# Optimization experiments

Measured on AMD Instinct MI355X. Metric: run time of the kernel, lower is better.

## Reference

```python
import math
import jax, jax.numpy as jnp
from jax import lax

D_MODEL = 1024
BATCH = 32
SEQ = 256
DEPTH = 2
DEC_BATCH = 8
DEC_SEQ = 1024
PAST_LEN = 256

GRID_W = 64
HEAD_DIM = 64
N_Q_HEADS = 8
N_KV_HEADS = 2
Q_PER_KV = N_Q_HEADS // N_KV_HEADS
ATTN_WIDTH = N_Q_HEADS * HEAD_DIM
KV_WIDTH = N_KV_HEADS * HEAD_DIM
FOURIER_WIDTH = D_MODEL // 4
FOURIER_GROUPS = 4
FOURIER_GROUP_DIM = FOURIER_WIDTH // FOURIER_GROUPS
HYENA_WIDTH = D_MODEL // 4
HYENA_ORDER = 2
HYENA_PROJ = (HYENA_ORDER + 1) * HYENA_WIDTH
SHORT_CONV = 3
HYENA_EMB_DIM = 33
HYENA_BANDS = (HYENA_EMB_DIM - 1) // 2
HYENA_FILTER_WIDTH = 64
HYENA_MIN_DECAY = 3.07
HYENA_MAX_DECAY = 15.35
MIX_WIDTH = FOURIER_WIDTH + HYENA_WIDTH + ATTN_WIDTH
IN_WIDTH = FOURIER_WIDTH + HYENA_PROJ + ATTN_WIDTH + 2 * KV_WIDTH
WINDOW = 128
BLOCK = 128
ROPE_BASE = 10000.0
D_FF = 2816
N_SUB = 3
RMS_EPS = 1e-6


F32 = jnp.float32


def rmsnorm(x, g):
    xf = x.astype(F32)
    y = xf * lax.rsqrt(jnp.mean(xf * xf, axis=-1, keepdims=True) + RMS_EPS)
    return (y * g.astype(F32)).astype(x.dtype)


def modulation(cvec, w, b):
    m = jax.nn.silu(cvec) @ w + b
    return m.reshape(m.shape[0], 1, N_SUB, 3, D_MODEL)


def swiglu(h, wg, wu, wd):
    return (jax.nn.silu(h @ wg) * (h @ wu)) @ wd


def fourier_mix(u):
    b, n, _ = u.shape
    uf = u.astype(F32).reshape(b, n, FOURIER_GROUPS, FOURIER_GROUP_DIM)
    y = jnp.fft.fft2(uf, axes=(1, 3), norm='ortho').real
    return y.reshape(b, n, FOURIER_WIDTH).astype(u.dtype)


def short_conv(x, w):
    n = x.shape[1]
    pad = SHORT_CONV // 2
    xp = jnp.pad(x, ((0, 0), (pad, pad), (0, 0)))
    return sum(xp[:, i:i + n] * w[i] for i in range(SHORT_CONV))


def hyena_filters(n, w1, b1, w2, b2, w3, freq, decay):
    d = jnp.arange(n, dtype=F32)
    t = jnp.linspace(0.0, 1.0, n, dtype=F32)[:, None]
    f = jnp.linspace(1e-4, HYENA_BANDS - 1, HYENA_BANDS, dtype=F32)
    ang = (2.0 * math.pi / n) * d[:, None] * f[None, :]
    feats = jnp.concatenate([t, jnp.cos(ang), -jnp.sin(ang)], axis=-1)
    fr = freq.astype(F32)
    h = jnp.sin(fr * (feats @ w1.astype(F32) + b1.astype(F32)))
    h = jnp.sin(fr * (h @ w2.astype(F32) + b2.astype(F32)))
    h = (h @ w3.astype(F32)).reshape(n, 2, HYENA_ORDER, HYENA_WIDTH)
    window = jnp.exp(-t[:, :, None] * jnp.abs(decay.astype(F32))[None])
    h = h * window[:, None]
    fwd, bwd = h[:, 0], h[:, 1]
    return jnp.concatenate([fwd, jnp.zeros_like(fwd[:1]), bwd[:0:-1]], axis=0)


def fft_long_conv(u, k, bias):
    n = u.shape[1]
    uf = jnp.fft.rfft(u.astype(F32), n=2 * n, axis=1)
    kf = jnp.fft.rfft(k, n=2 * n, axis=0)
    y = jnp.fft.irfft(uf * kf[None], n=2 * n, axis=1)[:, :n] / (2 * n)
    return (y + u.astype(F32) * bias.astype(F32)).astype(u.dtype)


def hyena_mix(u, conv_w, w1, b1, w2, b2, w3, freq, decay, bias):
    z = short_conv(u, conv_w)
    v, g1, g2 = jnp.split(z, HYENA_ORDER + 1, axis=-1)
    k = hyena_filters(u.shape[1], w1, b1, w2, b2, w3, freq, decay)
    z = g1 * fft_long_conv(v, k[:, 0], bias[0])
    return g2 * fft_long_conv(z, k[:, 1], bias[1])


def rope_half(x, ang):
    c = jnp.cos(ang)[None, :, None, :]
    s = jnp.sin(ang)[None, :, None, :]
    x1, x2 = jnp.split(x.astype(F32), 2, axis=-1)
    return jnp.concatenate([x1 * c - x2 * s, x2 * c + x1 * s], axis=-1)


def axial_rope(x):
    n = x.shape[1]
    rows = n // GRID_W
    row = jnp.repeat(jnp.arange(rows, dtype=F32), GRID_W)
    col = jnp.tile(jnp.arange(GRID_W, dtype=F32), rows)
    half = HEAD_DIM // 2
    inv = ROPE_BASE ** (-jnp.arange(0, half, 2, dtype=F32) / half)
    xr, xc = jnp.split(x, 2, axis=-1)
    out = jnp.concatenate([rope_half(xr, row[:, None] * inv[None]),
                           rope_half(xc, col[:, None] * inv[None])], axis=-1)
    return out.astype(x.dtype)


def latent_attention(q, k, v, ck, cv, sink):
    b, n = q.shape[:2]
    nb = n // BLOCK
    c_len = ck.shape[1]
    scale = HEAD_DIM ** -0.5
    qb = q.reshape(b, nb, BLOCK, N_KV_HEADS, Q_PER_KV, HEAD_DIM)
    pad = ((0, 0), (BLOCK, BLOCK), (0, 0), (0, 0))
    kb = jnp.pad(k, pad).reshape(b, nb + 2, BLOCK, N_KV_HEADS, HEAD_DIM)
    vb = jnp.pad(v, pad).reshape(b, nb + 2, BLOCK, N_KV_HEADS, HEAD_DIM)
    band = lambda t: jnp.concatenate([t[:, :-2], t[:, 1:-1], t[:, 2:]], axis=2)
    kband, vband = band(kb), band(vb)
    qi = jnp.arange(BLOCK)
    kj = jnp.arange(3 * BLOCK)
    blk = jnp.arange(nb)
    rel = kj[None, :] - BLOCK - qi[:, None]
    kpos = (blk[:, None] - 1) * BLOCK + kj[None, :]
    valid = (jnp.abs(rel) <= WINDOW)[None] & ((kpos >= 0) & (kpos < n))[:, None, :]
    s_loc = jnp.einsum('bnqhgd,bnshd->bnhgqs', qb, kband, preferred_element_type=F32) * scale
    s_loc = jnp.where(valid[None, :, None, None], s_loc, -jnp.inf)
    s_ctx = jnp.einsum('bnqhgd,bchd->bnhgqc', qb, ck, preferred_element_type=F32) * scale
    s_sink = jnp.broadcast_to(sink.astype(F32).reshape(N_KV_HEADS, Q_PER_KV)[None, None, :, :, None, None],
                              s_loc.shape[:-1] + (1,))
    p = jax.nn.softmax(jnp.concatenate([s_loc, s_ctx, s_sink], axis=-1), axis=-1)
    s_w = 3 * BLOCK
    o = (jnp.einsum('bnhgqs,bnshd->bnqhgd', p[..., :s_w].astype(v.dtype), vband)
         + jnp.einsum('bnhgqc,bchd->bnqhgd', p[..., s_w:s_w + c_len].astype(cv.dtype), cv))
    return o.reshape(b, n, ATTN_WIDTH)


def context_attention(q, k, v, sink):
    b, c_len = q.shape[:2]
    nq = c_len // BLOCK
    scale = HEAD_DIM ** -0.5
    qb = q.reshape(b, nq, BLOCK, N_KV_HEADS, Q_PER_KV, HEAD_DIM).transpose(1, 0, 2, 3, 4, 5)
    sink_col = sink.astype(F32).reshape(N_KV_HEADS, Q_PER_KV)

    def one_block(qblk):
        s = jnp.einsum('bqhgd,bchd->bhgqc', qblk, k, preferred_element_type=F32) * scale
        s_sink = jnp.broadcast_to(sink_col[None, :, :, None, None], s.shape[:-1] + (1,))
        p = jax.nn.softmax(jnp.concatenate([s, s_sink], axis=-1), axis=-1)[..., :c_len]
        return jnp.einsum('bhgqc,bchd->bqhgd', p.astype(v.dtype), v)

    o = lax.map(one_block, qb)
    return o.transpose(1, 0, 2, 3, 4, 5).reshape(b, c_len, ATTN_WIDTH)


def trunk_layer(x, m, latent, ctx_k, ctx_v, g, wg, wu, wd, w_in, w_out, conv_w,
                f_w1, f_b1, f_w2, f_b2, f_w3, f_freq, decay, hbias, sink):
    b, n, _ = x.shape
    h = rmsnorm(x, g[0]) * (1 + m[:, :, 0, 1]) + m[:, :, 0, 0]
    x = x + 0.5 * m[:, :, 0, 2] * rmsnorm(swiglu(h, wg[0], wu[0], wd[0]), g[1])
    h = rmsnorm(x, g[2]) * (1 + m[:, :, 1, 1]) + m[:, :, 1, 0]
    p = h @ w_in
    o1 = FOURIER_WIDTH
    o2 = o1 + HYENA_PROJ
    o3 = o2 + ATTN_WIDTH
    o4 = o3 + KV_WIDTH
    y_f = fourier_mix(p[..., :o1])
    y_h = hyena_mix(p[..., o1:o2], conv_w, f_w1, f_b1, f_w2, f_b2, f_w3, f_freq, decay, hbias)
    q = p[..., o2:o3].reshape(b, n, N_Q_HEADS, HEAD_DIM)
    k = p[..., o3:o4].reshape(b, n, N_KV_HEADS, HEAD_DIM)
    v = p[..., o4:].reshape(b, n, N_KV_HEADS, HEAD_DIM)
    if latent:
        y_a = latent_attention(axial_rope(q), axial_rope(k), v, ctx_k, ctx_v, sink)
    else:
        y_a = context_attention(q, k, v, sink)
    y = jnp.concatenate([y_f, y_h, y_a], axis=-1) @ w_out
    x = x + m[:, :, 1, 2] * rmsnorm(y, g[3])
    h = rmsnorm(x, g[4]) * (1 + m[:, :, 2, 1]) + m[:, :, 2, 0]
    x = x + 0.5 * m[:, :, 2, 2] * rmsnorm(swiglu(h, wg[1], wu[1], wd[1]), g[5])
    return x, k, v


def setup_inputs(seed: int = 0) -> dict:
    key = jax.random.key(seed)
    ks = jax.random.split(key, 24)
    nrm = lambda k, shape, s: jax.random.normal(k, shape, F32) * s
    kv_cache_shape = (DEC_BATCH, DEPTH, PAST_LEN, N_KV_HEADS, HEAD_DIM)
    return {
        'x_prompt': nrm(ks[0], (BATCH, SEQ, D_MODEL), 1.0),
        'x_sample': nrm(ks[1], (DEC_BATCH, DEC_SEQ, D_MODEL), 1.0),
        'cache_k': nrm(ks[2], kv_cache_shape, 1.0),
        'cache_v': nrm(ks[3], kv_cache_shape, 1.0),
        'c': nrm(ks[4], (DEC_BATCH, D_MODEL), 1.0),
        'c_ctx': nrm(ks[5], (D_MODEL,), 1.0),
        'w_mod': nrm(ks[6], (DEPTH, D_MODEL, 3 * N_SUB * D_MODEL), 0.5 * D_MODEL ** -0.5),
        'b_mod': nrm(ks[7], (DEPTH, 3 * N_SUB * D_MODEL), 0.02),
        'norm_g': 1.0 + nrm(ks[8], (DEPTH, 2 * N_SUB, D_MODEL), 0.05),
        'ffn_w_gate': nrm(ks[9], (DEPTH, 2, D_MODEL, D_FF), D_MODEL ** -0.5),
        'ffn_w_up': nrm(ks[10], (DEPTH, 2, D_MODEL, D_FF), D_MODEL ** -0.5),
        'ffn_w_down': nrm(ks[11], (DEPTH, 2, D_FF, D_MODEL), D_FF ** -0.5),
        'w_in': nrm(ks[12], (DEPTH, D_MODEL, IN_WIDTH), D_MODEL ** -0.5),
        'w_out': nrm(ks[13], (DEPTH, MIX_WIDTH, D_MODEL), MIX_WIDTH ** -0.5),
        'hyena_conv_w': nrm(ks[14], (DEPTH, SHORT_CONV, HYENA_PROJ), SHORT_CONV ** -0.5),
        'hyena_f_w1': nrm(ks[15], (DEPTH, HYENA_EMB_DIM, HYENA_FILTER_WIDTH), HYENA_EMB_DIM ** -0.5),
# ... rest of the reference not shown
```

## Files before the change

kernel.hip:

```cpp
#include <hip/hip_runtime.h>
#include <hip/hip_cooperative_groups.h>
#include <cstdio>
namespace cg = cooperative_groups;

#define LAS __attribute__((address_space(3)))
#ifndef DUP_PA
#define DUP_PA 1
#endif
#ifndef DUP_PB
#define DUP_PB 1
#endif
#ifndef DUP_PC
#define DUP_PC 1
#endif
#ifndef DUP_PD
#define DUP_PD 1
#endif
#ifndef DUP_HY
#define DUP_HY 1
#endif
#ifndef DUP_AT
#define DUP_AT 1
#endif
#ifndef DUP_GEMM
#define DUP_GEMM 1
#endif
#ifndef DUP_MIX
#define DUP_MIX 1
#endif
#ifndef DUP_PREP
#define DUP_PREP 1
#endif
#ifndef DUP_SYNC
#define DUP_SYNC 1
#endif
#define GSYNC() do { for (int _s = 0; _s < DUP_SYNC; ++_s) xcd_barrier(xb); } while (0)
typedef unsigned short bf16_t;
typedef short bf16x8 __attribute__((ext_vector_type(8)));
// ... 221 lines not shown
            for (int b = 0; b < 2; ++b)
#pragma unroll
                for (int m = 0; m < 4; ++m)
#pragma unroll
                    for (int n = 0; n < 2; ++n) acc[a][b][m][n] = (f32x4){0.f, 0.f, 0.f, 0.f};
        cur = nxt; cA = nA; cB = nB; ++ui;
    }
    PG8_WAIT_V(0);
    if (wr == 0) PG8_BAR;
    PG8_BAR;
#undef PG8_SA
#undef PG8_SB
#undef PG8_STAGE
#undef PG8_LDA
#undef PG8_LDB
#undef PG8_MMA
#undef PG8_WAIT_V
#undef PG8_WAIT_L
#undef PG8_BAR
#undef PG8_SCHED
}
}

struct EpiSwiglu {
    bf16_t* O;
    __device__ __forceinline__ void operator()(const f32x4 (&acc)[2][2][4][2], const pg8::Unit& u, int wr, int wc, int fr, int fq) const {
        const int row0 = u.pm * 256 + wr * 64 + fr, col0 = u.pn * 128 + wc * 32 + 8 * fq;
#pragma unroll
        for (int ai = 0; ai < 2; ++ai)
#pragma unroll
            for (int m = 0; m < 4; ++m) {
                bf16_t* rowp = O + (size_t)(row0 + ai * 128 + m * 16) * DFF + col0;
                const f32x4 g0 = acc[ai][0][m][0], g1 = acc[ai][0][m][1], u0 = acc[ai][1][m][0], u1 = acc[ai][1][m][1];
                u32x4 w;
                w.x = cvt_pk_bf16(silu_f(g0[0]) * u0[0], silu_f(g0[1]) * u0[1]); w.y = cvt_pk_bf16(silu_f(g0[2]) * u0[2], silu_f(g0[3]) * u0[3]);
                w.z = cvt_pk_bf16(silu_f(g1[0]) * u1[0], silu_f(g1[1]) * u1[1]); w.w = cvt_pk_bf16(silu_f(g1[2]) * u1[2], silu_f(g1[3]) * u1[3]);
                *(u32x4*)rowp = w;
            }
    }
};
struct EpiYssq {
    bf16_t* Y; float* ssq;
    __device__ __forceinline__ void operator()(const f32x4 (&acc)[2][2][4][2], const pg8::Unit& u, int wr, int wc, int fr, int fq) const {
        const int row0 = u.pm * 256 + wr * 64 + fr, col0 = u.pn * 256 + wc * 32 + 8 * fq;
#pragma unroll
        for (int ai = 0; ai < 2; ++ai)
#pragma unroll
            for (int m = 0; m < 4; ++m) {
                const int row = row0 + ai * 128 + m * 16;
                bf16_t* rowp = Y + (size_t)row * D + col0;
                float s = 0.f;
#pragma unroll
                for (int bj = 0; bj < 2; ++bj) {
                    const f32x4 v0 = acc[ai][bj][m][0], v1 = acc[ai][bj][m][1];
                    s += v0[0] * v0[0] + v0[1] * v0[1] + v0[2] * v0[2] + v0[3] * v0[3] + v1[0] * v1[0] + v1[1] * v1[1] + v1[2] * v1[2] + v1[3] * v1[3];
                    u32x4 w; w.x = cvt_pk_bf16(v0[0], v0[1]); w.y = cvt_pk_bf16(v0[2], v0[3]); w.z = cvt_pk_bf16(v1[0], v1[1]); w.w = cvt_pk_bf16(v1[2], v1[3]);
                    *(u32x4*)(rowp + bj * 128) = w;
                }
                s += __shfl_xor(s, 16); s += __shfl_xor(s, 32);
                if (fq == 0) ssq[(size_t)row * 16 + u.pn * 4 + wc] = s;
            }
    }
};
struct EpiWin {
    bf16_t* ZT; bf16_t* HT; bf16_t* QB; bf16_t* KB; bf16_t* VB; const float* rope; float* newk; float* newv; int layer;
    __device__ __forceinline__ void operator()(const f32x4 (&acc)[2][2][4][2], const pg8::Unit& u, int wr, int wc, int fr, int fq) const {
        const int r0 = u.pm * 256 + wr * 64 + fr;
        const bool lat = u.pm >= 32;
        const int pn = u.pn;
// ... 57 lines not shown
                        else {
                            bf16_t* vb; size_t n_;
                            if (!lat) { vb = VB + (size_t)(row >> 8) * 128 * 256 + (row & 255); n_ = 256; } else { vb = VB + VT_LAT + (size_t)((row - NCTX) >> 10) * 128 * 1024 + (row & 1023); n_ = 1024; }
                            const int c0 = cc - 128;
#pragma unroll
                            for (int e = 0; e < 4; ++e) { vb[(size_t)(c0 + e) * n_] = f2bf(x1[e]); vb[(size_t)(c0 + 16 + e) * n_] = f2bf(x2[e]); }
                            continue;
                        }
                        u32x2 w1, w2; w1.x = cvt_pk_bf16(x1[0], x1[1]); w1.y = cvt_pk_bf16(x1[2], x1[3]); w2.x = cvt_pk_bf16(x2[0], x2[1]); w2.y = cvt_pk_bf16(x2[2], x2[3]);
                        *(u32x2*)dst = w1; *(u32x2*)(dst + 16) = w2;
                    }
                }
        }
    }
};
struct EpiFourier {
    bf16_t* YC; int rowbase, n;
    __device__ __forceinline__ void operator()(const f32x4 (&acc)[2][2][4][2], const pg8::Unit& u, int wr, int wc, int fr, int fq) const {
        const int kp0 = u.pm * 256 + wr * 64 + fr; const int b = u.pn;
#pragma unroll
        for (int ai = 0; ai < 2; ++ai)
#pragma unroll
            for (int m = 0; m < 4; ++m) {
                bf16_t* rowp = YC + (size_t)(rowbase + b * n + kp0 + ai * 128 + m * 16) * 1024 + wc * 32 + 4 * fq;
#pragma unroll
                for (int bj = 0; bj < 2; ++bj)
#pragma unroll
                    for (int nn = 0; nn < 2; ++nn) { const f32x4 v = acc[ai][bj][m][nn]; u32x2 w; w.x = cvt_pk_bf16(v[0], v[1]); w.y = cvt_pk_bf16(v[2], v[3]);
                        *(u32x2*)(rowp + bj * 128 + nn * 16) = w; }
            }
    }
};

struct TrUnit { const float* src; bf16_t* dst; int ld, k0, cbase, Kd, r0, perm; };
__device__ __forceinline__ TrUnit tr_unit_g(const Params& p, int kind, int idx, int w) {
    TrUnit t; unsigned char* ws = p.ws;
    if (kind == 0) { const int rg = w / 16, kb = w % 16; const int pn = rg >> 1, half = rg & 1;
        t.src = (half ? p.in[10] : p.in[9]) + (size_t)idx * 1024 * DFF; t.ld = DFF; t.k0 = kb * 64; t.cbase = pn * 128; t.dst = (bf16_t*)(ws + OFF_WGU + idx * SZ_WGU); t.Kd = 1024; t.r0 = rg * 128; t.perm = 1; }
    else if (kind == 1) { const int rg = w / 44, kb = w % 44;
        t.src = p.in[11] + (size_t)idx * DFF * 1024; t.ld = 1024; t.k0 = kb * 64; t.cbase = rg * 128; t.dst = (bf16_t*)(ws + OFF_WD + idx * SZ_WD); t.Kd = DFF; t.r0 = rg * 128; t.perm = 1; }
    else if (kind == 2) { const int rg = w / 16, kb = w % 16;
        t.src = p.in[13] + (size_t)idx * 1024 * 1024; t.ld = 1024; t.k0 = kb * 64; t.cbase = rg * 128; t.dst = (bf16_t*)(ws + OFF_WOUT + idx * SZ_WOUT); t.Kd = 1024; t.r0 = rg * 128; t.perm = 1; }
    else { const int rg = w / 16, kb = w % 16;
        t.src = p.in[12] + (size_t)idx * 1024 * INW; t.ld = INW; t.k0 = kb * 64; t.cbase = 256 + rg * 128; t.dst = (bf16_t*)(ws + OFF_WIN + idx * SZ_WIN); t.Kd = 1024; t.r0 = 512 + rg * 128; t.perm = 0; }
    return t;
}
__device__ __forceinline__ int tr_slot_count(int slot) { return slot == 0 ? 704 : slot == 1 ? 1376 : slot == 2 ? 1248 : slot == 3 ? 1184 : 352; }
__device__ __forceinline__ TrUnit tr_unit(const Params& p, int slot, int v) {
    if (slot == 0) return tr_unit_g(p, 0, 0, v);
    if (slot == 1) { if (v < 352) return tr_unit_g(p, 1, 0, v); v -= 352; if (v < 192) return tr_unit_g(p, 3, 0, v); v -= 192; if (v < 128) return tr_unit_g(p, 2, 0, v); return tr_unit_g(p, 0, 1, v - 128); }
    if (slot == 2) { if (v < 352) return tr_unit_g(p, 1, 1, v); v -= 352; if (v < 704) return tr_unit_g(p, 0, 2, v); return tr_unit_g(p, 3, 1, v - 704); }
    if (slot == 3) { if (v < 352) return tr_unit_g(p, 1, 2, v); v -= 352; if (v < 128) return tr_unit_g(p, 2, 1, v); return tr_unit_g(p, 0, 3, v - 128); }
    return tr_unit_g(p, 1, 3, v);
}
__device__ __forceinline__ void tr_load(const TrUnit& t, int tid, f32x4 (&v)[4]) {
#pragma unroll
    for (int i = 0; i < 4; ++i) { const int idx = tid + 512 * i, kk = idx >> 5, c4 = idx & 31;
        v[i] = *(const f32x4*)(t.src + (size_t)(t.k0 + kk) * t.ld + t.cbase + c4 * 4); }
}
__device__ __forceinline__ void tr_slot(const Params& p, float* lds, int slot, int blk, int nblk, int tid) {
    const int NU = tr_slot_count(slot);
    constexpr int TS = 132;
    f32x4 v[4];
    int u = blk;
    TrUnit cur; if (u < NU) { cur = tr_unit(p, slot, u); tr_load(cur, tid, v); }
    while (u < NU) {
#pragma unroll
        for (int i = 0; i < 4; ++i) { const int idx = tid + 512 * i, kk = idx >> 5, c4 = idx & 31; *(f32x4*)(lds + kk * TS + c4 * 4) = v[i]; }
        __syncthreads();
        const int un = u + nblk; TrUnit nxt = cur;
        if (un < NU) { nxt = tr_unit(p, slot, un); tr_load(nxt, tid, v); }
        { const int rr = tid >> 2, kc = tid & 3; const int cc = cur.perm ? ((rr & ~31) + perm32(rr & 31)) : rr;
            float x[16];
#pragma unroll
            for (int j = 0; j < 16; ++j) x[j] = lds[(kc * 16 + j) * TS + cc];
            u32x4 w0, w1; w0.x = pk_bf16(x[0], x[1]); w0.y = pk_bf16(x[2], x[3]); w0.z = pk_bf16(x[4], x[5]); w0.w = pk_bf16(x[6], x[7]);
            w1.x = pk_bf16(x[8], x[9]); w1.y = pk_bf16(x[10], x[11]); w1.z = pk_bf16(x[12], x[13]); w1.w = pk_bf16(x[14], x[15]);
            bf16_t* d = cur.dst + (size_t)(cur.r0 + rr) * cur.Kd + cur.k0 + kc * 16;
            *(u32x4*)d = w0; *(u32x4*)(d + 8) = w1; }
        __syncthreads();
        cur = nxt; u = un;
    }
}
__device__ void phase_prep(const Params& p, float* lds) {
    const int tid = opaque_tid(), nb = gridDim.x, bid = blockIdx.x;
    unsigned char* ws = p.ws;
    tr_slot(p, lds, 0, bid, nb, tid);
    __syncthreads();
    {
        float* tab = lds;
        if (tid < 64) { float sv, cv; sincosf(PI2 * (float)tid / 64.f, &sv, &cv); tab[tid] = cv; tab[64 + tid] = sv; }
        __syncthreads();
        const int lane = tid & 63, wv = tid >> 6;
        for (int u = bid * 8 + wv; u < 8192; u += nb * 8) {
            const int l = u >> 12, k = (u >> 2) & 1023, g = u & 3;
            const float* wrow = p.in[12] + ((size_t)l * 1024 + k) * INW + g * 64;
            const float wv_ = wrow[lane];
            float ac = 0.f, as = 0.f;
#pragma unroll 16
            for (int c = 0; c < 64; ++c) { const float w = __shfl(wv_, c); const int idx = (c * lane) & 63; ac += w * tab[idx]; as += w * tab[64 + idx]; }
            bf16_t* bt = (bf16_t*)(ws + OFF_WIN + l * SZ_WIN);
            bt[(size_t)(g * 64 + lane) * 1024 + k] = f2bf(ac);
            bt[(size_t)(256 + g * 64 + lane) * 1024 + k] = f2bf(as);
        }
        __syncthreads();
    }
    {
        float* sc = lds;
// ... 72 lines not shown
                g[d == 0 ? 2 * n - 1 : n - 1 + d] = d == 0 ? (bf16_t)0 : f2bf(acc[1][q] * win);
            }
        }
        __syncthreads();
    }
    __syncthreads();
    {
        bf16_t* FC = (bf16_t*)(ws + OFF_FC); bf16_t* FL = (bf16_t*)(ws + OFF_FL);
        const int gt = bid * NTHREADS + tid, gn = nb * NTHREADS;
        for (int i = gt; i < 256 * 512 + 1024 * 2048; i += gn) {
            int n, k, col; bf16_t* dst;
            if (i < 256 * 512) { n = 256; k = i >> 9; col = i & 511; dst = FC + i; } else { const int j = i - 256 * 512; n = 1024; k = j >> 11; col = j & 2047; dst = FL + j; }
            const int s = col >= n, t = col - s * n; const int ph = (k * t) & (n - 1);
            float sv, cv; sincosf(PI2 * (float)ph / (float)n, &sv, &cv);
            const float sc = rsqrtf(64.0f * (float)n);
            *dst = f2bf((s ? -sv : cv) * sc);
        }
        { bf16_t* CK = (bf16_t*)(ws + OFF_CKB); bf16_t* CV = (bf16_t*)(ws + OFF_CVT);
            for (int i = gt; i < 2 * 8 * 256 * 128; i += gn) {
                { const int c = i & 127, key = (i >> 7) & 255, b = (i >> 15) & 7, l = i >> 18;
                    CK[i] = f2bf(p.in[2][(((size_t)b * 2 + l) * 256 + key) * 128 + c]); }
                { const int key = i & 255, c = (i >> 8) & 127, b = (i >> 15) & 7, l = i >> 18;
                    CV[i] = f2bf(p.in[3][(((size_t)b * 2 + l) * 256 + key) * 128 + c]); }
            } }
        if (bid == 0) for (int i = tid; i < 64 * 16; i += NTHREADS) { const int pos = i >> 4, j = i & 15; const float inv = powf(10000.0f, -(float)(2 * j) / 32.0f);
            float sv, cv; sincosf((float)pos * inv, &sv, &cv); float* rp = (float*)(ws + OFF_ROPE); rp[2 * i] = cv; rp[2 * i + 1] = sv; }
    }
    __syncthreads();
}

template <int MODE>
__device__ void phase_row(const Params& p, int lpost, int spost, int lpre, int spre) {
    const int tid_ = opaque_tid(); const int lane = tid_ & 63, wv = tid_ >> 6;
    const float* mod = (const float*)(p.ws + OFF_MOD);
    const bf16_t* Y = (const bf16_t*)(p.ws + OFF_Y); const float* ssq = (const float*)(p.ws + OFF_SSQ);
    bf16_t* H = (bf16_t*)(p.ws + OFF_H);
    const float factor = (spost == 1) ? 1.0f : 0.5f;
    const int stride = gridDim.x * 8;
    for (int row0 = blockIdx.x * 8 + wv; row0 < NTOK; row0 += 2 * stride) {
        f32x4 x[2][4]; u32x2 yv[2][4]; f32x4 sq[2][4]; int bc[2]; bool ok[2];
#pragma unroll
        for (int q = 0; q < 2; ++q) {
            const int row = row0 + q * stride; ok[q] = row < NTOK; const int rw = ok[q] ? row : row0;
            bc[q] = rw < NCTX ? 0 : 1 + ((rw - NCTX) >> 10);
            if (MODE == 0) { const float* src = rw < NCTX ? p.in[0] + (size_t)rw * D : p.in[1] + (size_t)(rw - NCTX) * D;
#pragma unroll
                for (int j = 0; j < 4; ++j) x[q][j] = *(const f32x4*)(src + j * 256 + lane * 4); }
            else {
                const float* xsrc = (lpost == 0 && spost == 0) ? (rw < NCTX ? p.in[0] + (size_t)rw * D : p.in[1] + (size_t)(rw - NCTX) * D) : p.out + (size_t)rw * D;
#pragma unroll
                for (int j = 0; j < 4; ++j) { x[q][j] = *(const f32x4*)(xsrc + j * 256 + lane * 4); yv[q][j] = *(const u32x2*)(Y + (size_t)rw * D + j * 256 + lane * 4); }
                const f32x4* sp = (const f32x4*)(ssq + (size_t)rw * 16);
#pragma unroll
                for (int j = 0; j < 4; ++j) sq[q][j] = sp[j];
            }
        }
#pragma unroll
        for (int q = 0; q < 2; ++q) {
            const int row = row0 + q * stride;
            if (!ok[q]) continue;
            float* xr = p.out + (size_t)row * D;
            if (MODE != 0) {
                float tot = 0.f;
#pragma unroll
                for (int j = 0; j < 4; ++j) tot += (sq[q][j][0] + sq[q][j][1]) + (sq[q][j][2] + sq[q][j][3]);
                const float rstd = rsqrtf(tot * (1.0f / 1024.0f) + EPS) * factor;
                const float* gate = mod + ((size_t)lpost * 9 + bc[q]) * 9216 + spost * 3072 + 2048;
                const float* gp = p.in[8] + (lpost * 6 + 2 * spost + 1) * 1024;
#pragma unroll
                for (int j = 0; j < 4; ++j) { const int c = j * 256 + lane * 4;
                    const f32x4 gt = *(const f32x4*)(gate + c), gg = *(const f32x4*)(gp + c);
                    x[q][j][0] += gt[0] * gg[0] * rstd * __uint_as_float(yv[q][j].x << 16);
                    x[q][j][1] += gt[1] * gg[1] * rstd * __uint_as_float(yv[q][j].x & 0xFFFF0000u);
                    x[q][j][2] += gt[2] * gg[2] * rstd * __uint_as_float(yv[q][j].y << 16);
                    x[q][j][3] += gt[3] * gg[3] * rstd * __uint_as_float(yv[q][j].y & 0xFFFF0000u); }
            }
            if (MODE != 0) {
#pragma unroll
                for (int j = 0; j < 4; ++j) *(f32x4*)(xr + j * 256 + lane * 4) = x[q][j]; }
            if (MODE != 2) {
                float s = 0.f;
#pragma unroll
                for (int j = 0; j < 4; ++j) s += x[q][j][0] * x[q][j][0] + x[q][j][1] * x[q][j][1] + x[q][j][2] * x[q][j][2] + x[q][j][3] * x[q][j][3];
#pragma unroll
                for (int o = 32; o >= 1; o >>= 1) s += __shfl_xor(s, o);
                const float rs = rsqrtf(s * (1.0f / 1024.0f) + EPS);
                const float* mb = mod + ((size_t)lpre * 9 + bc[q]) * 9216 + spre * 3072;
                const float* gp = p.in[8] + (lpre * 6 + 2 * spre) * 1024;
#pragma unroll
                for (int j = 0; j < 4; ++j) { const int c = j * 256 + lane * 4;
                    const f32x4 sh = *(const f32x4*)(mb + c), scl = *(const f32x4*)(mb + 1024 + c), gg = *(const f32x4*)(gp + c);
                    f32x4 hh;
#pragma unroll
                    for (int e = 0; e < 4; ++e) hh[e] = x[q][j][e] * rs * gg[e] * (1.0f + scl[e]) + sh[e];
                    u32x2 w; w.x = pk_bf16(hh[0], hh[1]); w.y = pk_bf16(hh[2], hh[3]);
                    *(u32x2*)(H + (size_t)row * D + c) = w; }
            }
        }
    }
}

constexpr int AT_KROWB = 144;
constexpr int AT_VROWB_A = 784, AT_VROWB_B = 528;
constexpr int AT_OFF_V = 320 * AT_KROWB;
struct AttnState { f32x16 O0, O1; float m, lsum; };
template <bool MASK>
__device__ __forceinline__ void attn_tiles(AttnState& st, const bf16x8 (&qf)[4], const LAS unsigned char* Kl, const LAS unsigned char* Vl, int vrowb, int t0, int t1, int dk0, int r, int h) {
    for (int t = t0; t < t1; ++t) {
        const LAS unsigned char* kp = Kl + (t * 32 + r) * AT_KROWB + h * 16;
        bf16x8 kf[4];
#pragma unroll
        for (int kk = 0; kk < 4; ++kk) kf[kk] = *(const LAS bf16x8*)(kp + kk * 32);
        const LAS unsigned char* vp = Vl + r * vrowb + (t * 32 + 4 * h) * 2;
        u32x2 vraw[2][2][2];
#pragma unroll
        for (int dt = 0; dt < 2; ++dt)
#pragma unroll
            for (int s = 0; s < 2; ++s)
#pragma unroll
                for (int q = 0; q < 2; ++q) vraw[dt][s][q] = *(const LAS u32x2*)(vp + dt * 32 * vrowb + (16 * s + 8 * q) * 2);
        f32x16 S;
#pragma unroll
        for (int i = 0; i < 16; ++i) S[i] = 0.f;
#pragma unroll
        for (int kk = 0; kk < 4; ++kk) S = __builtin_amdgcn_mfma_f32_32x32x16_bf16(kf[kk], qf[kk], S, 0, 0, 0);
        if (MASK) {
            const int dk = dk0 + t * 32;
            if (dk <= -128 || dk >= 128) {
#pragma unroll
// ... 180 lines not shown
            const u32x2 uin = *(const LAS u32x2*)(lds + (o ? OFF_U2 : OFF_U) + bcol * UROWB + (PAD + t0) * 2);
            const u32x2 gin = *(const LAS u32x2*)(lds + (o ? OFF_G2 : OFF_G1) + (bcol * n + t0) * 2);
            float y[4];
            y[0] = __uint_as_float(gin.x << 16) * (acc[4 * g] + bias * __uint_as_float(uin.x << 16));
            y[1] = __uint_as_float(gin.x & 0xFFFF0000u) * (acc[4 * g + 1] + bias * __uint_as_float(uin.x & 0xFFFF0000u));
            y[2] = __uint_as_float(gin.y << 16) * (acc[4 * g + 2] + bias * __uint_as_float(uin.y << 16));
            y[3] = __uint_as_float(gin.y & 0xFFFF0000u) * (acc[4 * g + 3] + bias * __uint_as_float(uin.y & 0xFFFF0000u));
            if (o == 0) { u32x2 w; w.x = pk_bf16(y[0], y[1]); w.y = pk_bf16(y[2], y[3]);
                *(LAS u32x2*)(lds + OFF_U2 + bcol * UROWB + (PAD + t0) * 2) = w; }
            else { bf16_t* dst = YC + (size_t)(rowbase + bcol * n + t0) * 1024 + 256 + c;
#pragma unroll
                for (int e = 0; e < 4; ++e) dst[(size_t)e * 1024] = f2bf(y[e]); }
        }
        __syncthreads();
    }
}
__device__ void hyena_mfma(const Params& p, int l, LAS unsigned char* lds) {
    const int tid = opaque_tid();
    const bf16_t* HT = (const bf16_t*)(p.ws + OFF_HT);
    const bf16_t* gl = (const bf16_t*)(p.ws + OFF_FILT) + (size_t)l * G_L;
    for (int u = blockIdx.x; u < 512; u += gridDim.x) {
        if (u < 256) hyena_unit<8, 32>(p, l, u, HT + HT_LAT, NCTX, gl + G_CTX, lds, tid);
        else hyena_unit<32, 8>(p, l, u - 256, HT, 0, gl, lds, tid);
    }
}


struct OneUnit { int pm, pn;
    __device__ __forceinline__ bool next(int i, pg8::Unit& u) const { if (i) return false; u.pm = pm; u.pn = pn; return true; }
    __device__ __forceinline__ void a_ready(const pg8::Unit&) const {}
    __device__ __forceinline__ void done(const pg8::Unit&) const {} };
__device__ void mixer_phase(const Params& p, int l, LAS unsigned char* lds) {
    constexpr int NU = 32 + 256 + 256 + 32 + 256 + 256;
    unsigned char* ws = p.ws; asm volatile("" : "+s"(ws));
    unsigned* ctr = (unsigned*)(ws + OFF_BAR) + 64 * l;
    volatile LAS unsigned* slot = (volatile LAS unsigned*)(lds + 149 * 1024 + 8);
    const bf16_t* HT = (const bf16_t*)(ws + OFF_HT);
    const bf16_t* gl = (const bf16_t*)(ws + OFF_FILT) + (size_t)l * G_L;
    int u = blockIdx.x;
    while (u < NU) {
        unsigned ticket = 0;
        if (threadIdx.x == 0) ticket = __hip_atomic_fetch_add(ctr, 1u, __ATOMIC_RELAXED, __HIP_MEMORY_SCOPE_AGENT);
        const int tid = opaque_tid();
        if (u < 32) {
            pg8::Gemm g{(const bf16_t*)(ws + OFF_FL), (const bf16_t*)(ws + OFF_ZT) + ZT_LAT, 1024, 2048, 2048, 2048, 2048};
            OneUnit S{u & 3, u >> 2}; EpiFourier E{(bf16_t*)(ws + OFF_YCAT), NCTX, 1024};
            pg8::gemm_phase(lds, g, S, E);
        } else if (u < 288) attn_unit(p, l, u - 32, lds, tid);
        else if (u < 544) hyena_unit<8, 32>(p, l, u - 288, HT + HT_LAT, NCTX, gl + G_CTX, lds, tid);
        else if (u < 576) {
            pg8::Gemm g{(const bf16_t*)(ws + OFF_FC), (const bf16_t*)(ws + OFF_ZT), 256, 8192, 512, 512, 512};
            OneUnit S{0, u - 544}; EpiFourier E{(bf16_t*)(ws + OFF_YCAT), 0, 256};
            pg8::gemm_phase(lds, g, S, E);
        } else if (u < 832) attn_unit(p, l, 256 + (u - 576), lds, tid);
        else hyena_unit<32, 8>(p, l, u - 832, HT, 0, gl, lds, tid);
        if (threadIdx.x == 0) *slot = ticket + 256u;
        __syncthreads();
        u = (int)*slot;
        __syncthreads();
    }
}

__global__ void __launch_bounds__(NTHREADS, 2) fwd_megakernel(Params p) {
    extern __shared__ __attribute__((aligned(16))) unsigned char shm[];
    cg::grid_group grid = cg::this_grid();
    LAS unsigned char* lds = (LAS unsigned char*)shm;
    float* ldsf = (float*)shm;
    unsigned char* ws = p.ws;
    const int G = gridDim.x, c = blockIdx.x;

    volatile LAS unsigned* xst = (volatile LAS unsigned*)(lds + 149 * 1024);
    if (threadIdx.x < 4) xst[threadIdx.x] = 0u;
    __syncthreads();
    const XcdBarrier xb = xcd_barrier_post((unsigned*)(ws + OFF_BAR), xst);
    for (int _d = 0; _d < DUP_PREP; ++_d) { phase_prep(p, ldsf); __syncthreads(); }
    if (p.ws == nullptr) grid.sync();
    GSYNC();
    phase_row<0>(p, 0, 0, 0, 0);
    GSYNC();
    for (int l = 0; l < 2; ++l) {
        for (int s = 0; s < 3; ++s) {
            unsigned char* ws = p.ws; asm volatile("" : "+s"(ws));
            if (s != 1) {
                const int fs = s >> 1;
                { pg8::Gemm g{(const bf16_t*)(ws + OFF_H), (const bf16_t*)(ws + OFF_WGU + (l * 2 + fs) * SZ_WGU), NTOK, 5632, 1024, 1024, 1024};
                    pg8::StaticOrder S; S.init(g.M, g.N, G, c); EpiSwiglu E{(bf16_t*)(ws + OFF_ACT)};
                    for (int _d = 0; _d < DUP_GEMM; ++_d) pg8::gemm_phase(lds, g, S, E); }
                { int cc = c, gg = G; asm volatile("" : "+s"(cc), "+s"(gg));
                    if (cc >= 1408 - 5 * gg) { __syncthreads(); tr_slot(p, ldsf, 1 + l * 2 + fs, cc - (1408 - 5 * gg), gg - (1408 - 5 * gg), opaque_tid()); } }
                GSYNC();
                { pg8::Gemm g{(const bf16_t*)(ws + OFF_ACT), (const bf16_t*)(ws + OFF_WD + (l * 2 + fs) * SZ_WD), NTOK, 1024, DFF, DFF, DFF};
                    pg8::StaticOrder S; S.init(g.M, g.N, G, c); EpiYssq E{(bf16_t*)(ws + OFF_Y), (float*)(ws + OFF_SSQ)};
                    for (int _d = 0; _d < DUP_GEMM; ++_d) pg8::gemm_phase(lds, g, S, E); }
                GSYNC();
            } else {
                { pg8::Gemm g{(const bf16_t*)(ws + OFF_H), (const bf16_t*)(ws + OFF_WIN + l * SZ_WIN), NTOK, 2048, 1024, 1024, 1024};
                    pg8::StaticOrder S; S.init(g.M, g.N, G, c);
                    EpiWin E{(bf16_t*)(ws + OFF_ZT), (bf16_t*)(ws + OFF_HT), (bf16_t*)(ws + OFF_QB), (bf16_t*)(ws + OFF_KB), (bf16_t*)(ws + OFF_VB), (const float*)(ws + OFF_ROPE),
                             p.out + (size_t)NTOK * D, p.out + (size_t)NTOK * D + (size_t)32 * 2 * 256 * 128, l};
                    for (int _d = 0; _d < DUP_GEMM; ++_d) pg8::gemm_phase(lds, g, S, E); }
                GSYNC();
                mixer_phase(p, l, lds);
                GSYNC();
                { pg8::Gemm g{(const bf16_t*)(ws + OFF_YCAT), (const bf16_t*)(ws + OFF_WOUT + l * SZ_WOUT), NTOK, 1024, 1024, 1024, 1024};
                    pg8::StaticOrder S; S.init(g.M, g.N, G, c); EpiYssq E{(bf16_t*)(ws + OFF_Y), (float*)(ws + OFF_SSQ)};
                    for (int _d = 0; _d < DUP_GEMM; ++_d) pg8::gemm_phase(lds, g, S, E); }
                GSYNC();
            }
            if (l == 1 && s == 2) phase_row<2>(p, l, s, 0, 0);
            else { const int ln = s == 2 ? l + 1 : l, sn = s == 2 ? 0 : s + 1; phase_row<1>(p, l, s, ln, sn); }
            if (!(l == 1 && s == 2)) GSYNC();
        }
    }
}

// ... 25 lines not shown
```

Baseline: 1.804 ms.

## Fold log2e into gate weights, restructure row-norm phase with hoisted modulation

The SwiGLU gate and up weights are pre-scaled during the bf16 transpose (gate by log2e, up by ln2), so the epilogue can compute silu with raw exp2 and rcp intrinsics on the scaled gate instead of calling silu_f. The row-normalization phase now gives each wave 8 consecutive rows and computes the gate, gamma, scale and shift coefficients once per 8-row group rather than once per row. Several workspace pointers are cast to the global address space so the compiler can emit global rather than flat memory instructions. The weight pre-scaling and the fast rcp/exp2 add bf16 rounding and approximation error, and the new row loop assumes NTOK is a multiple of 8 and that an 8-row group never spans two requests.

```diff
diff --git a/kernel.hip b/kernel.hip
--- a/kernel.hip
+++ b/kernel.hip
@@ -4,6 +4,7 @@
 namespace cg = cooperative_groups;
 
 #define LAS __attribute__((address_space(3)))
+#define GAS __attribute__((address_space(1)))
 #ifndef DUP_PA
 #define DUP_PA 1
 #endif
@@ -291,9 +292,12 @@
             for (int m = 0; m < 4; ++m) {
                 bf16_t* rowp = O + (size_t)(row0 + ai * 128 + m * 16) * DFF + col0;
                 const f32x4 g0 = acc[ai][0][m][0], g1 = acc[ai][0][m][1], u0 = acc[ai][1][m][0], u1 = acc[ai][1][m][1];
+                f32x4 r0, r1;
+#pragma unroll
+                for (int e = 0; e < 4; ++e) { r0[e] = __builtin_amdgcn_rcpf(1.0f + __builtin_amdgcn_exp2f(-g0[e])); r1[e] = __builtin_amdgcn_rcpf(1.0f + __builtin_amdgcn_exp2f(-g1[e])); }
+                const f32x4 o0 = (g0 * u0) * r0, o1 = (g1 * u1) * r1;
                 u32x4 w;
-                w.x = cvt_pk_bf16(silu_f(g0[0]) * u0[0], silu_f(g0[1]) * u0[1]); w.y = cvt_pk_bf16(silu_f(g0[2]) * u0[2], silu_f(g0[3]) * u0[3]);
-                w.z = cvt_pk_bf16(silu_f(g1[0]) * u1[0], silu_f(g1[1]) * u1[1]); w.w = cvt_pk_bf16(silu_f(g1[2]) * u1[2], silu_f(g1[3]) * u1[3]);
+                w.x = pk_bf16(o0[0], o0[1]); w.y = pk_bf16(o0[2], o0[3]); w.z = pk_bf16(o1[0], o1[1]); w.w = pk_bf16(o1[2], o1[3]);
                 *(u32x4*)rowp = w;
             }
     }
@@ -417,10 +421,10 @@
     }
 };
 
-struct TrUnit { const float* src; bf16_t* dst; int ld, k0, cbase, Kd, r0, perm; };
+struct TrUnit { const float* src; bf16_t* dst; int ld, k0, cbase, Kd, r0, perm; float scale; };
 __device__ __forceinline__ TrUnit tr_unit_g(const Params& p, int kind, int idx, int w) {
-    TrUnit t; unsigned char* ws = p.ws;
-    if (kind == 0) { const int rg = w / 16, kb = w % 16; const int pn = rg >> 1, half = rg & 1;
+    TrUnit t; unsigned char* ws = p.ws; t.scale = 1.0f;
+    if (kind == 0) { const int rg = w / 16, kb = w % 16; const int pn = rg >> 1, half = rg & 1; t.scale = half ? 0.6931471805599453f : 1.4426950408889634f;
         t.src = (half ? p.in[10] : p.in[9]) + (size_t)idx * 1024 * DFF; t.ld = DFF; t.k0 = kb * 64; t.cbase = pn * 128; t.dst = (bf16_t*)(ws + OFF_WGU + idx * SZ_WGU); t.Kd = 1024; t.r0 = rg * 128; t.perm = 1; }
     else if (kind == 1) { const int rg = w / 44, kb = w % 44;
         t.src = p.in[11] + (size_t)idx * DFF * 1024; t.ld = 1024; t.k0 = kb * 64; t.cbase = rg * 128; t.dst = (bf16_t*)(ws + OFF_WD + idx * SZ_WD); t.Kd = DFF; t.r0 = rg * 128; t.perm = 1; }
@@ -458,7 +462,7 @@
         { const int rr = tid >> 2, kc = tid & 3; const int cc = cur.perm ? ((rr & ~31) + perm32(rr & 31)) : rr;
             float x[16];
 #pragma unroll
-            for (int j = 0; j < 16; ++j) x[j] = lds[(kc * 16 + j) * TS + cc];
+            for (int j = 0; j < 16; ++j) x[j] = lds[(kc * 16 + j) * TS + cc] * cur.scale;
             u32x4 w0, w1; w0.x = pk_bf16(x[0], x[1]); w0.y = pk_bf16(x[2], x[3]); w0.z = pk_bf16(x[4], x[5]); w0.w = pk_bf16(x[6], x[7]);
             w1.x = pk_bf16(x[8], x[9]); w1.y = pk_bf16(x[10], x[11]); w1.z = pk_bf16(x[12], x[13]); w1.w = pk_bf16(x[14], x[15]);
             bf16_t* d = cur.dst + (size_t)(cur.r0 + rr) * cur.Kd + cur.k0 + kc * 16;
@@ -597,69 +601,70 @@
 template <int MODE>
 __device__ void phase_row(const Params& p, int lpost, int spost, int lpre, int spre) {
     const int tid_ = opaque_tid(); const int lane = tid_ & 63, wv = tid_ >> 6;
-    const float* mod = (const float*)(p.ws + OFF_MOD);
-    const bf16_t* Y = (const bf16_t*)(p.ws + OFF_Y); const float* ssq = (const float*)(p.ws + OFF_SSQ);
-    bf16_t* H = (bf16_t*)(p.ws + OFF_H);
+    GAS unsigned char* wsg = (GAS unsigned char*)p.ws; asm volatile("" : "+s"(wsg));
+    const GAS float* mod = (const GAS float*)(wsg + OFF_MOD);
+    const GAS bf16_t* Y = (const GAS bf16_t*)(wsg + OFF_Y); const GAS float* ssq = (const GAS float*)(wsg + OFF_SSQ);
+    GAS bf16_t* H = (GAS bf16_t*)(wsg + OFF_H);
     const float factor = (spost == 1) ? 1.0f : 0.5f;
-    const int stride = gridDim.x * 8;
-    for (int row0 = blockIdx.x * 8 + wv; row0 < NTOK; row0 += 2 * stride) {
-        f32x4 x[2][4]; u32x2 yv[2][4]; f32x4 sq[2][4]; int bc[2]; bool ok[2];
-#pragma unroll
-        for (int q = 0; q < 2; ++q) {
-            const int row = row0 + q * stride; ok[q] = row < NTOK; const int rw = ok[q] ? row : row0;
-            bc[q] = rw < NCTX ? 0 : 1 + ((rw - NCTX) >> 10);
-            if (MODE == 0) { const float* src = rw < NCTX ? p.in[0] + (size_t)rw * D : p.in[1] + (size_t)(rw - NCTX) * D;
-#pragma unroll
-                for (int j = 0; j < 4; ++j) x[q][j] = *(const f32x4*)(src + j * 256 + lane * 4); }
-            else {
-                const float* xsrc = (lpost == 0 && spost == 0) ? (rw < NCTX ? p.in[0] + (size_t)rw * D : p.in[1] + (size_t)(rw - NCTX) * D) : p.out + (size_t)rw * D;
-#pragma unroll
-                for (int j = 0; j < 4; ++j) { x[q][j] = *(const f32x4*)(xsrc + j * 256 + lane * 4); yv[q][j] = *(const u32x2*)(Y + (size_t)rw * D + j * 256 + lane * 4); }
-                const f32x4* sp = (const f32x4*)(ssq + (size_t)rw * 16);
-#pragma unroll
-                for (int j = 0; j < 4; ++j) sq[q][j] = sp[j];
-            }
-        }
-#pragma unroll
-        for (int q = 0; q < 2; ++q) {
-            const int row = row0 + q * stride;
-            if (!ok[q]) continue;
-            float* xr = p.out + (size_t)row * D;
-            if (MODE != 0) {
-                float tot = 0.f;
-#pragma unroll
-                for (int j = 0; j < 4; ++j) tot += (sq[q][j][0] + sq[q][j][1]) + (sq[q][j][2] + sq[q][j][3]);
-                const float rstd = rsqrtf(tot * (1.0f / 1024.0f) + EPS) * factor;
-                const float* gate = mod + ((size_t)lpost * 9 + bc[q]) * 9216 + spost * 3072 + 2048;
-                const float* gp = p.in[8] + (lpost * 6 + 2 * spost + 1) * 1024;
-#pragma unroll
-                for (int j = 0; j < 4; ++j) { const int c = j * 256 + lane * 4;
-                    const f32x4 gt = *(const f32x4*)(gate + c), gg = *(const f32x4*)(gp + c);
-                    x[q][j][0] += gt[0] * gg[0] * rstd * __uint_as_float(yv[q][j].x << 16);
-                    x[q][j][1] += gt[1] * gg[1] * rstd * __uint_as_float(yv[q][j].x & 0xFFFF0000u);
-                    x[q][j][2] += gt[2] * gg[2] * rstd * __uint_as_float(yv[q][j].y << 16);
-                    x[q][j][3] += gt[3] * gg[3] * rstd * __uint_as_float(yv[q][j].y & 0xFFFF0000u); }
-            }
-            if (MODE != 0) {
-#pragma unroll
-                for (int j = 0; j < 4; ++j) *(f32x4*)(xr + j * 256 + lane * 4) = x[q][j]; }
-            if (MODE != 2) {
-                float s = 0.f;
-#pragma unroll
-                for (int j = 0; j < 4; ++j) s += x[q][j][0] * x[q][j][0] + x[q][j][1] * x[q][j][1] + x[q][j][2] * x[q][j][2] + x[q][j][3] * x[q][j][3];
-#pragma unroll
-                for (int o = 32; o >= 1; o >>= 1) s += __shfl_xor(s, o);
-                const float rs = rsqrtf(s * (1.0f / 1024.0f) + EPS);
-                const float* mb = mod + ((size_t)lpre * 9 + bc[q]) * 9216 + spre * 3072;
-                const float* gp = p.in[8] + (lpre * 6 + 2 * spre) * 1024;
-#pragma unroll
-                for (int j = 0; j < 4; ++j) { const int c = j * 256 + lane * 4;
-                    const f32x4 sh = *(const f32x4*)(mb + c), scl = *(const f32x4*)(mb + 1024 + c), gg = *(const f32x4*)(gp + c);
-                    f32x4 hh;
-#pragma unroll
-                    for (int e = 0; e < 4; ++e) hh[e] = x[q][j][e] * rs * gg[e] * (1.0f + scl[e]) + sh[e];
-                    u32x2 w; w.x = pk_bf16(hh[0], hh[1]); w.y = pk_bf16(hh[2], hh[3]);
-                    *(u32x2*)(H + (size_t)row * D + c) = w; }
+    for (int rbase = (blockIdx.x * 8 + wv) * 8; rbase < NTOK; rbase += gridDim.x * 64) {
+        const int bc = rbase < NCTX ? 0 : 1 + ((rbase - NCTX) >> 10);
+        f32x4 coef[4], gsc[4], sh[4];
+        if (MODE != 0) { const GAS float* gate = mod + ((size_t)lpost * 9 + bc) * 9216 + spost * 3072 + 2048; const float* gp = p.in[8] + (lpost * 6 + 2 * spost + 1) * 1024;
+#pragma unroll
+            for (int j = 0; j < 4; ++j) { const int c = j * 256 + lane * 4; coef[j] = *(const GAS f32x4*)(gate + c) * *(const f32x4*)(gp + c) * factor; } }
+        if (MODE != 2) { const GAS float* mb = mod + ((size_t)lpre * 9 + bc) * 9216 + spre * 3072; const float* gp = p.in[8] + (lpre * 6 + 2 * spre) * 1024;
+#pragma unroll
+            for (int j = 0; j < 4; ++j) { const int c = j * 256 + lane * 4; sh[j] = *(const GAS f32x4*)(mb + c); gsc[j] = *(const f32x4*)(gp + c) * (*(const GAS f32x4*)(mb + 1024 + c) + 1.0f); } }
+#pragma unroll 1
+        for (int rp = 0; rp < 8; rp += 2) {
+            f32x4 x[2][4]; u32x2 yv[2][4]; f32x4 sq[2][4];
+#pragma unroll
+            for (int q = 0; q < 2; ++q) {
+                const int rw = rbase + rp + q;
+                if (MODE == 0 || (lpost == 0 && spost == 0)) { const float* src = rw < NCTX ? p.in[0] + (size_t)rw * D : p.in[1] + (size_t)(rw - NCTX) * D;
+#pragma unroll
+                    for (int j = 0; j < 4; ++j) x[q][j] = *(const f32x4*)(src + j * 256 + lane * 4); }
+                else {
+#pragma unroll
+                    for (int j = 0; j < 4; ++j) x[q][j] = *(const f32x4*)(p.out + (size_t)rw * D + j * 256 + lane * 4); }
+                if (MODE != 0) {
+#pragma unroll
+                    for (int j = 0; j < 4; ++j) yv[q][j] = *(const GAS u32x2*)(Y + (size_t)rw * D + j * 256 + lane * 4);
+                    const GAS f32x4* sp = (const GAS f32x4*)(ssq + (size_t)rw * 16);
+#pragma unroll
+                    for (int j = 0; j < 4; ++j) sq[q][j] = sp[j];
+                }
+            }
+#pragma unroll
+            for (int q = 0; q < 2; ++q) {
+                const int row = rbase + rp + q;
+                if (MODE != 0) {
+                    float tot = 0.f;
+#pragma unroll
+                    for (int j = 0; j < 4; ++j) tot += (sq[q][j][0] + sq[q][j][1]) + (sq[q][j][2] + sq[q][j][3]);
+                    const float rstd = rsqrtf(tot * (1.0f / 1024.0f) + EPS);
+#pragma unroll
+                    for (int j = 0; j < 4; ++j) {
+                        x[q][j][0] += coef[j][0] * rstd * __uint_as_float(yv[q][j].x << 16);
+                        x[q][j][1] += coef[j][1] * rstd * __uint_as_float(yv[q][j].x & 0xFFFF0000u);
+                        x[q][j][2] += coef[j][2] * rstd * __uint_as_float(yv[q][j].y << 16);
+                        x[q][j][3] += coef[j][3] * rstd * __uint_as_float(yv[q][j].y & 0xFFFF0000u); }
+#pragma unroll
+                    for (int j = 0; j < 4; ++j) *(f32x4*)(p.out + (size_t)row * D + j * 256 + lane * 4) = x[q][j];
+                }
+                if (MODE != 2) {
+                    float s = 0.f;
+#pragma unroll
+                    for (int j = 0; j < 4; ++j) s += x[q][j][0] * x[q][j][0] + x[q][j][1] * x[q][j][1] + x[q][j][2] * x[q][j][2] + x[q][j][3] * x[q][j][3];
+#pragma unroll
+                    for (int o = 32; o >= 1; o >>= 1) s += __shfl_xor(s, o);
+                    const float rs = rsqrtf(s * (1.0f / 1024.0f) + EPS);
+#pragma unroll
+                    for (int j = 0; j < 4; ++j) { const int c = j * 256 + lane * 4;
+                        const f32x4 hh = x[q][j] * rs * gsc[j] + sh[j];
+                        u32x2 w; w.x = pk_bf16(hh[0], hh[1]); w.y = pk_bf16(hh[2], hh[3]);
+                        *(GAS u32x2*)(H + (size_t)row * D + c) = w; }
+                }
             }
         }
     }
@@ -906,7 +911,7 @@
     __device__ __forceinline__ void done(const pg8::Unit&) const {} };
 __device__ void mixer_phase(const Params& p, int l, LAS unsigned char* lds) {
     constexpr int NU = 32 + 256 + 256 + 32 + 256 + 256;
-    unsigned char* ws = p.ws; asm volatile("" : "+s"(ws));
+    GAS unsigned char* wsg = (GAS unsigned char*)p.ws; asm volatile("" : "+s"(wsg)); unsigned char* ws = (unsigned char*)wsg;
     unsigned* ctr = (unsigned*)(ws + OFF_BAR) + 64 * l;
     volatile LAS unsigned* slot = (volatile LAS unsigned*)(lds + 149 * 1024 + 8);
     const bf16_t* HT = (const bf16_t*)(ws + OFF_HT);
@@ -954,7 +959,7 @@
     GSYNC();
     for (int l = 0; l < 2; ++l) {
         for (int s = 0; s < 3; ++s) {
-            unsigned char* ws = p.ws; asm volatile("" : "+s"(ws));
+            GAS unsigned char* wsg = (GAS unsigned char*)p.ws; asm volatile("" : "+s"(wsg)); unsigned char* ws = (unsigned char*)wsg;
             if (s != 1) {
                 const int fs = s >> 1;
                 { pg8::Gemm g{(const bf16_t*)(ws + OFF_H), (const bf16_t*)(ws + OFF_WGU + (l * 2 + fs) * SZ_WGU), NTOK, 5632, 1024, 1024, 1024};
```

Measured after the change: 1.733 ms. 1.04x faster.
